# Optimization experiments

Hardware: AMD Instinct MI355X
Metric: run time of the kernel (lower is better)

## Reference

```python
"""One inference step (DEPTH layers) of a hybrid chunk-causal streaming encoder.

Per layer: h = RMSNorm(x); ONE combined input projection h @ w_in whose columns are split among
  * head group A (Conformer convolution module, 512 channels): GLU -> causal depthwise conv (width 31)
    -> LayerNorm over channels -> swish
  * head group B (differential attention, 4 heads, q/k head dim 64 per map, value dim 128):
    softmax(q1 k1^T + bias) - lambda * softmax(q2 k2^T + bias) over the block-causal chunk mask,
    T5 relative-position bias (32 buckets, table shared by all layers), per-head RMSNorm * (1 - lambda_init)
  outputs concatenated over groups -> ONE output projection -> residual add;
then h2 = RMSNorm(x); PEER product-key single-neuron expert retrieval (16384 experts, 8 heads, top-16)
-> residual add. A final RMSNorm closes the trunk.

Inputs:
  x_prompt   (BATCH, SEQ, D_MODEL)            first SEQ frames of BATCH new streams (positions 0..SEQ-1)
  x_sample   (DEC_BATCH, DEC_SEQ, D_MODEL)    next frames of DEC_BATCH running streams (positions PAST_LEN..)
  cache_k    (DEPTH, DEC_BATCH, PAST_LEN, N_HEADS, 2, HEAD_DIM)  cached k1/k2 rows
  cache_v    (DEPTH, DEC_BATCH, PAST_LEN, N_HEADS, V_DIM)        cached value rows
  state_conv (DEPTH, DEC_BATCH, CONV_WIDTH-1, C_CONV)            last GLU outputs feeding the depthwise conv
  + weights.
Returns the tuple
  (y_prompt  (BATCH, SEQ, D_MODEL),
   y_sample  (DEC_BATCH, DEC_SEQ, D_MODEL),
   k_prompt  (DEPTH, BATCH, SEQ, N_HEADS, 2, HEAD_DIM),
   v_prompt  (DEPTH, BATCH, SEQ, N_HEADS, V_DIM),
   conv_prompt (DEPTH, BATCH, CONV_WIDTH-1, C_CONV),
   k_sample  (DEPTH, DEC_BATCH, DEC_SEQ, N_HEADS, 2, HEAD_DIM),
   v_sample  (DEPTH, DEC_BATCH, DEC_SEQ, N_HEADS, V_DIM),
   conv_sample (DEPTH, DEC_BATCH, CONV_WIDTH-1, C_CONV)).
"""
import math
import jax, jax.numpy as jnp
from jax import lax

D_MODEL = 1024
BATCH = 16
SEQ = 2048
DEPTH = 1
DEC_BATCH = 8
DEC_SEQ = 64
PAST_LEN = 2048

CHUNK = 64
D_MIX = D_MODEL
C_CONV = D_MIX // 2
CONV_WIDTH = 31
N_HEADS = 4
HEAD_DIM = (D_MIX - C_CONV) // (2 * N_HEADS)
V_DIM = 2 * HEAD_DIM
QK_WIDTH = N_HEADS * 2 * HEAD_DIM
ATTN_WIDTH = N_HEADS * V_DIM
D_IN = 2 * C_CONV + 2 * QK_WIDTH + ATTN_WIDTH
N_BUCKETS = 32
MAX_DISTANCE = 128
Q_BLOCK = 128
N_KEYS = 128
N_EXPERTS = N_KEYS * N_KEYS
R_HEADS = 8
TOPK = 16
D_QUERY = 256
D_HALF = D_QUERY // 2
PEER_BLOCK = 128
EPS = 1e-6
NEG = -1e30


def _lambda_init(layer):
    return 0.8 - 0.6 * math.exp(-0.3 * layer)


def _rmsnorm(x, g):
    xf = x.astype(jnp.float32)
    y = xf * lax.rsqrt(jnp.mean(xf * xf, axis=-1, keepdims=True) + EPS)
    return (y * g.astype(jnp.float32)).astype(x.dtype)


def _rel_bucket(rel):
    nb = N_BUCKETS // 2
    max_exact = nb // 2
    ret = jnp.where(rel > 0, nb, 0)
    n = jnp.abs(rel)
    nf = jnp.maximum(n, 1).astype(jnp.float32)
    large = max_exact + (jnp.log(nf / max_exact) / math.log(MAX_DISTANCE / max_exact)
                         * (nb - max_exact)).astype(jnp.int32)
    large = jnp.minimum(large, nb - 1)
    return ret + jnp.where(n < max_exact, n, large)


def _project(x, g_mix, w_in):
    B, S, _ = x.shape
    z = _rmsnorm(x, g_mix) @ w_in
    glu_in, q, k, v = jnp.split(z, [2 * C_CONV, 2 * C_CONV + QK_WIDTH, 2 * C_CONV + 2 * QK_WIDTH], axis=-1)
    a = glu_in[..., :C_CONV] * jax.nn.sigmoid(glu_in[..., C_CONV:])
    q = q.reshape(B, S, N_HEADS, 2, HEAD_DIM)
    k = k.reshape(B, S, N_HEADS, 2, HEAD_DIM)
    v = v.reshape(B, S, N_HEADS, V_DIM)
    return a, q, k, v


def _conv_branch(a, left, conv_w, conv_b, ln_g, ln_b):
    padded = jnp.concatenate([left, a], axis=1)
    y = lax.conv_general_dilated(padded, conv_w[:, None, :], window_strides=(1,), padding='VALID',
                                 dimension_numbers=('NWC', 'WIO', 'NWC'), feature_group_count=C_CONV)
    yf = (y + conv_b).astype(jnp.float32)
    mu = jnp.mean(yf, axis=-1, keepdims=True)
    var = jnp.mean((yf - mu) ** 2, axis=-1, keepdims=True)
    yn = (yf - mu) * lax.rsqrt(var + EPS) * ln_g.astype(jnp.float32) + ln_b.astype(jnp.float32)
    return jax.nn.silu(yn).astype(a.dtype), padded[:, -(CONV_WIDTH - 1):]


def _diff_attn(q, k, v, q_pos, k_pos, rel_bias, lam):
    logits = jnp.einsum('bqhmd,bkhmd->bhmqk', q, k).astype(jnp.float32) * (HEAD_DIM ** -0.5)
    bias = jnp.moveaxis(rel_bias[_rel_bucket(k_pos[None, :] - q_pos[:, None])].astype(jnp.float32), -1, 0)
    logits = logits + bias[None, :, None]
    mask = (k_pos[None, :] // CHUNK) <= (q_pos[:, None] // CHUNK)
    p = jax.nn.softmax(jnp.where(mask, logits, NEG), axis=-1)
    attn = p[:, :, 0] - lam * p[:, :, 1]
    return jnp.einsum('bhqk,bkhe->bqhe', attn.astype(v.dtype), v)


def _subln(o, g, lambda_init):
    of = o.astype(jnp.float32)
    y = of * lax.rsqrt(jnp.mean(of * of, axis=-1, keepdims=True) + EPS) * g.astype(jnp.float32)
    y = y * (1.0 - lambda_init)
    B, S = o.shape[:2]
    return y.reshape(B, S, ATTN_WIDTH).astype(o.dtype)


def _peer(h, w_query, sub_keys, peer_u, peer_v):
    B, S, D = h.shape
    T = B * S
    n_blk = -(-T // PEER_BLOCK)
    flat = jnp.pad(h.reshape(T, D), ((0, n_blk * PEER_BLOCK - T), (0, 0))).reshape(n_blk, PEER_BLOCK, D)

    def one_block(xb):
        q = (xb @ w_query).reshape(PEER_BLOCK, R_HEADS, 2, D_HALF)
        s = jnp.einsum('trpd,rpnd->trpn', q, sub_keys).astype(jnp.float32)
        s_top, i_top = lax.top_k(s, TOPK)
        cand = s_top[:, :, 0, :, None] + s_top[:, :, 1, None, :]
        cand_idx = i_top[:, :, 0, :, None] * N_KEYS + i_top[:, :, 1, None, :]
        best, pos = lax.top_k(cand.reshape(PEER_BLOCK, R_HEADS, TOPK * TOPK), TOPK)
        idx = jnp.take_along_axis(cand_idx.reshape(PEER_BLOCK, R_HEADS, TOPK * TOPK), pos, axis=-1)
        gate = jax.nn.softmax(best, axis=-1)
        act = jax.nn.gelu(jnp.einsum('trkd,td->trk', peer_u[idx], xb).astype(jnp.float32), approximate=False)
        coef = (gate * act).astype(xb.dtype)
        return jnp.einsum('trk,trkd->td', coef, peer_v[idx])

    out = lax.map(one_block, flat)
    return out.reshape(n_blk * PEER_BLOCK, D)[:T].reshape(B, S, D)


def setup_inputs(seed: int = 0) -> dict:
    key = jax.random.key(seed)
    ks = jax.random.split(key, 24)
    nrm = lambda k, shape, s: jax.random.normal(k, shape, jnp.float32) * s
    return {
        "x_prompt": nrm(ks[0], (BATCH, SEQ, D_MODEL), 1.0),
        "x_sample": nrm(ks[1], (DEC_BATCH, DEC_SEQ, D_MODEL), 1.0),
        "cache_k": nrm(ks[2], (DEPTH, DEC_BATCH, PAST_LEN, N_HEADS, 2, HEAD_DIM), 1.0),
        "cache_v": nrm(ks[3], (DEPTH, DEC_BATCH, PAST_LEN, N_HEADS, V_DIM), 1.0),
        "state_conv": nrm(ks[4], (DEPTH, DEC_BATCH, CONV_WIDTH - 1, C_CONV), 0.5),
        "g_mix": 1.0 + nrm(ks[5], (DEPTH, D_MODEL), 0.02),
        "w_in": nrm(ks[6], (DEPTH, D_MODEL, D_IN), D_MODEL ** -0.5),
        "conv_w": nrm(ks[7], (DEPTH, CONV_WIDTH, C_CONV), CONV_WIDTH ** -0.5),
        "conv_b": nrm(ks[8], (DEPTH, C_CONV), 0.02),
        "conv_ln_g": 1.0 + nrm(ks[9], (DEPTH, C_CONV), 0.02),
        "conv_ln_b": nrm(ks[10], (DEPTH, C_CONV), 0.02),
        "lambda_q1": nrm(ks[11], (DEPTH, HEAD_DIM), 0.1),
        "lambda_k1": nrm(ks[12], (DEPTH, HEAD_DIM), 0.1),
        "lambda_q2": nrm(ks[13], (DEPTH, HEAD_DIM), 0.1),
        "lambda_k2": nrm(ks[14], (DEPTH, HEAD_DIM), 0.1),
        "subln_g": 1.0 + nrm(ks[15], (DEPTH, V_DIM), 0.02),
        "rel_bias": nrm(ks[16], (N_BUCKETS, N_HEADS), 0.5),
        "w_out": nrm(ks[17], (DEPTH, D_MIX, D_MODEL), D_MIX ** -0.5),
        "g_ffn": 1.0 + nrm(ks[18], (DEPTH, D_MODEL), 0.02),
        "w_query": nrm(ks[19], (DEPTH, D_MODEL, R_HEADS * D_QUERY), D_MODEL ** -0.5),
        "sub_keys": nrm(ks[20], (DEPTH, R_HEADS, 2, N_KEYS, D_HALF), D_HALF ** -0.5),
        "peer_u": nrm(ks[21], (DEPTH, N_EXPERTS, D_MODEL), D_MODEL ** -0.5),
        "peer_v": nrm(ks[22], (DEPTH, N_EXPERTS, D_MODEL), 0.25),
        "g_final": 1.0 + nrm(ks[23], (D_MODEL,), 0.02),
    }


def reference(x_prompt, x_sample, cache_k, cache_v, state_conv, g_mix, w_in, conv_w, conv_b,
              conv_ln_g, conv_ln_b, lambda_q1, lambda_k1, lambda_q2, lambda_k2, subln_g, rel_bias,
              w_out, g_ffn, w_query, sub_keys, peer_u, peer_v, g_final):
    B, S, _ = x_prompt.shape
    Bd, Sd, _ = x_sample.shape
    past = cache_k.shape[2]
    pos_p = jnp.arange(S, dtype=jnp.int32)
    pos_s = past + jnp.arange(Sd, dtype=jnp.int32)
    pos_all = jnp.arange(past + Sd, dtype=jnp.int32)

    xp, xs = x_prompt, x_sample
    kp_l, vp_l, cp_l, ks_l, vs_l, cs_l = [], [], [], [], [], []
    for l in range(DEPTH):
        lam_init = _lambda_init(l)
        lam = (jnp.exp(jnp.sum(lambda_q1[l].astype(jnp.float32) * lambda_k1[l].astype(jnp.float32)))
               - jnp.exp(jnp.sum(lambda_q2[l].astype(jnp.float32) * lambda_k2[l].astype(jnp.float32)))
               + lam_init)

        a_p, q_p, k_p, v_p = _project(xp, g_mix[l], w_in[l])
        zero_left = jnp.zeros((B, CONV_WIDTH - 1, C_CONV), a_p.dtype)
        conv_p, tail_p = _conv_branch(a_p, zero_left, conv_w[l], conv_b[l], conv_ln_g[l], conv_ln_b[l])
        outs = []
        for start in range(0, S, Q_BLOCK):
            stop = start + Q_BLOCK
            outs.append(_diff_attn(q_p[:, start:stop], k_p[:, :stop], v_p[:, :stop],
                                   pos_p[start:stop], pos_p[:stop], rel_bias, lam))
        att_p = _subln(jnp.concatenate(outs, axis=1), subln_g[l], lam_init)
        xp = xp + jnp.concatenate([conv_p, att_p], axis=-1) @ w_out[l]
        xp = xp + _peer(_rmsnorm(xp, g_ffn[l]), w_query[l], sub_keys[l], peer_u[l], peer_v[l])

        a_s, q_s, k_s, v_s = _project(xs, g_mix[l], w_in[l])
        conv_s, tail_s = _conv_branch(a_s, state_conv[l], conv_w[l], conv_b[l], conv_ln_g[l], conv_ln_b[l])
        keys = jnp.concatenate([cache_k[l], k_s], axis=1)
        vals = jnp.concatenate([cache_v[l], v_s], axis=1)
        att_s = _subln(_diff_attn(q_s, keys, vals, pos_s, pos_all, rel_bias, lam), subln_g[l], lam_init)
        xs = xs + jnp.concatenate([conv_s, att_s], axis=-1) @ w_out[l]
        xs = xs + _peer(_rmsnorm(xs, g_ffn[l]), w_query[l], sub_keys[l], peer_u[l], peer_v[l])

        kp_l.append(k_p); vp_l.append(v_p); cp_l.append(tail_p)
        ks_l.append(k_s); vs_l.append(v_s); cs_l.append(tail_s)

    y_prompt = _rmsnorm(xp, g_final)
    y_sample = _rmsnorm(xs, g_final)
    return (y_prompt, y_sample, jnp.stack(kp_l), jnp.stack(vp_l), jnp.stack(cp_l),
            jnp.stack(ks_l), jnp.stack(vs_l), jnp.stack(cs_l))
```

## Files before the change

kernel.hip:

```cpp
#include <hip/hip_runtime.h>
#include <hip/hip_cooperative_groups.h>
#include <cstdio>
#include <cstdint>
#include <cmath>
namespace cg = cooperative_groups;
#define CE_(a, b) do { const float t_ = fmaxf(a, b); b = fminf(a, b); a = t_; } while (0)
#define SORT16_DESC(V, O) do { CE_(V[(O)+0], V[(O)+1]); CE_(V[(O)+2], V[(O)+3]); CE_(V[(O)+0], V[(O)+2]); CE_(V[(O)+1], V[(O)+3]); CE_(V[(O)+1], V[(O)+2]); CE_(V[(O)+4], V[(O)+5]); CE_(V[(O)+6], V[(O)+7]); CE_(V[(O)+4], V[(O)+6]); CE_(V[(O)+5], V[(O)+7]); CE_(V[(O)+5], V[(O)+6]); CE_(V[(O)+0], V[(O)+4]); CE_(V[(O)+2], V[(O)+6]); CE_(V[(O)+2], V[(O)+4]); CE_(V[(O)+1], V[(O)+5]); CE_(V[(O)+3], V[(O)+7]); CE_(V[(O)+3], V[(O)+5]); CE_(V[(O)+1], V[(O)+2]); CE_(V[(O)+3], V[(O)+4]); CE_(V[(O)+5], V[(O)+6]); CE_(V[(O)+8], V[(O)+9]); CE_(V[(O)+10], V[(O)+11]); CE_(V[(O)+8], V[(O)+10]); CE_(V[(O)+9], V[(O)+11]); CE_(V[(O)+9], V[(O)+10]); CE_(V[(O)+12], V[(O)+13]); CE_(V[(O)+14], V[(O)+15]); CE_(V[(O)+12], V[(O)+14]); CE_(V[(O)+13], V[(O)+15]); CE_(V[(O)+13], V[(O)+14]); CE_(V[(O)+8], V[(O)+12]); CE_(V[(O)+10], V[(O)+14]); CE_(V[(O)+10], V[(O)+12]); CE_(V[(O)+9], V[(O)+13]); CE_(V[(O)+11], V[(O)+15]); CE_(V[(O)+11], V[(O)+13]); CE_(V[(O)+9], V[(O)+10]); CE_(V[(O)+11], V[(O)+12]); CE_(V[(O)+13], V[(O)+14]); CE_(V[(O)+0], V[(O)+8]); CE_(V[(O)+4], V[(O)+12]); CE_(V[(O)+4], V[(O)+8]); CE_(V[(O)+2], V[(O)+10]); CE_(V[(O)+6], V[(O)+14]); CE_(V[(O)+6], V[(O)+10]); CE_(V[(O)+2], V[(O)+4]); CE_(V[(O)+6], V[(O)+8]); CE_(V[(O)+10], V[(O)+12]); CE_(V[(O)+1], V[(O)+9]); CE_(V[(O)+5], V[(O)+13]); CE_(V[(O)+5], V[(O)+9]); CE_(V[(O)+3], V[(O)+11]); CE_(V[(O)+7], V[(O)+15]); CE_(V[(O)+7], V[(O)+11]); CE_(V[(O)+3], V[(O)+5]); CE_(V[(O)+7], V[(O)+9]); CE_(V[(O)+11], V[(O)+13]); CE_(V[(O)+1], V[(O)+2]); CE_(V[(O)+3], V[(O)+4]); CE_(V[(O)+5], V[(O)+6]); CE_(V[(O)+7], V[(O)+8]); CE_(V[(O)+9], V[(O)+10]); CE_(V[(O)+11], V[(O)+12]); CE_(V[(O)+13], V[(O)+14]); } while (0)
#define BITONIC16_DESC(V, O) do { CE_(V[(O)+0], V[(O)+8]); CE_(V[(O)+1], V[(O)+9]); CE_(V[(O)+2], V[(O)+10]); CE_(V[(O)+3], V[(O)+11]); CE_(V[(O)+4], V[(O)+12]); CE_(V[(O)+5], V[(O)+13]); CE_(V[(O)+6], V[(O)+14]); CE_(V[(O)+7], V[(O)+15]); CE_(V[(O)+0], V[(O)+4]); CE_(V[(O)+1], V[(O)+5]); CE_(V[(O)+2], V[(O)+6]); CE_(V[(O)+3], V[(O)+7]); CE_(V[(O)+8], V[(O)+12]); CE_(V[(O)+9], V[(O)+13]); CE_(V[(O)+10], V[(O)+14]); CE_(V[(O)+11], V[(O)+15]); CE_(V[(O)+0], V[(O)+2]); CE_(V[(O)+1], V[(O)+3]); CE_(V[(O)+4], V[(O)+6]); CE_(V[(O)+5], V[(O)+7]); CE_(V[(O)+8], V[(O)+10]); CE_(V[(O)+9], V[(O)+11]); CE_(V[(O)+12], V[(O)+14]); CE_(V[(O)+13], V[(O)+15]); CE_(V[(O)+0], V[(O)+1]); CE_(V[(O)+2], V[(O)+3]); CE_(V[(O)+4], V[(O)+5]); CE_(V[(O)+6], V[(O)+7]); CE_(V[(O)+8], V[(O)+9]); CE_(V[(O)+10], V[(O)+11]); CE_(V[(O)+12], V[(O)+13]); CE_(V[(O)+14], V[(O)+15]); } while (0)
namespace pg8 {
#define PG8_LAS __attribute__((address_space(3)))
typedef unsigned short bf16_t;
typedef short bf16x8 __attribute__((ext_vector_type(8)));
typedef float f32x4 __attribute__((ext_vector_type(4)));
typedef unsigned u32x4 __attribute__((ext_vector_type(4)));
constexpr int BM = 256, BK = 64, HALF = 128, HTB = HALF * BK * 2  , STAGE_BYTES = 8 * HTB, NXCD = 8, WGM = 8;

__host__ __device__ __forceinline__ int lds_byte(int r, int c) { const int st = (r >> 4) * 2 + (c >> 5), rr = r & 15, cc = c & 31, ob = rr * 64 + cc * 2; return st * 1024 + (ob ^ (((ob >> 9) & 1) << 5)); }
__host__ __device__ __forceinline__ void stage_rc(int b, int& R, int& C) { const int st = b / 1024, sb = b % 1024, swz = sb ^ (((sb >> 9) & 1) << 5); R = (st >> 1) * 16 + swz / 64; C = (st & 1) * 32 + (swz % 64) / 2; }
__host__ __device__ __forceinline__ int perm32(int rho) { const int n = rho >> 4, i = rho & 15; return 8 * (i >> 2) + 4 * n + (i & 3); }

struct Unit { int pm, pn; };
struct Gemm { const bf16_t* A; const bf16_t* Bt; int M, N, K; };

struct StaticOrder {
// ... 559 lines not shown
    const bf16_t* Vb = kind == 0 ? (const bf16_t*)(p.ws + WS_VP) + (size_t)bb * 2048 * 512 + h * 128 : (const bf16_t*)(p.ws + WS_VS) + (size_t)bb * SKV * 512 + h * 128;
    bf16_t* MIX = (bf16_t*)(p.ws + WS_MIX);
    const int qrow0 = kind == 0 ? bb * 2048 + qblk * 128 : NP + bb * 64;
    const int qpos0 = kind == 0 ? qblk * 128 : 2048;
    const int ntiles = kind == 0 ? 2 * qblk + 2 : 33;
    const int rg = wid & 3, map = wid >> 2, r32 = lane & 31, hi = lane >> 5;
    const bool active = kind == 0 ? true : (rg < 2);
    const int cw = kind == 0 ? 2 * qblk + (rg >> 1) : 32;
    const int qw0 = qpos0 + 32 * rg;
    const int qabs = qw0 + r32;

    bf16x8 qf[4];
    if (active) {
        const bf16_t* qp = Q + (size_t)(qrow0 + 32 * rg + r32) * 512 + h * 128 + map * 64 + 8 * hi;
#pragma unroll
        for (int s = 0; s < 4; ++s) qf[s] = *(const bf16x8*)(qp + 16 * s);
    } else {
#pragma unroll
        for (int s = 0; s < 4; ++s) qf[s] = (bf16x8){0, 0, 0, 0, 0, 0, 0, 0};
    }
    float m = 0.f, l = 0.f;
    f32x16 negm;
#pragma unroll
    for (int r = 0; r < 16; ++r) negm[r] = 0.f;
    f32x16 o[4];
#pragma unroll
    for (int mt = 0; mt < 4; ++mt)
#pragma unroll
        for (int r = 0; r < 16; ++r) o[mt][r] = 0.f;

    const int srow0 = tid >> 4, sch = tid & 15;
    const LAS float* btab = (const LAS float*)(lds + L_BIAS) + h * 320;
    const int vlane = (4 * hi + ((lane & 15) >> 2)) * VPITCH + (16 * ((lane >> 4) & 1) + 4 * (lane & 3)) * 2;
    u32x4 kA[2], vA[2], kB[2], vB[2];
#define ATT_LOAD(KR, VR, T) do { _Pragma("unroll") for (int i_ = 0; i_ < 2; ++i_) { const size_t off_ = (size_t)((T) * 64 + srow0 + 32 * i_) * 512 + sch * 8; KR[i_] = *(const u32x4*)(Kb + off_); VR[i_] = *(const u32x4*)(Vb + off_); } } while (0)
#define ATT_STORE(KR, VR, BUF) do { _Pragma("unroll") for (int i_ = 0; i_ < 2; ++i_) { \
        *(LAS u32x4*)(lds + L_KV + (BUF) * KV_BYTES + (srow0 + 32 * i_) * KPITCH + sch * 16) = KR[i_]; \
        *(LAS u32x4*)(lds + L_KV + (BUF) * KV_BYTES + 64 * KPITCH + (srow0 + 32 * i_) * VPITCH + sch * 16) = VR[i_]; } } while (0)
    auto compute = [&](int t, int buf) {
        const LAS unsigned char* kbuf = lds + L_KV + buf * KV_BYTES;
        const LAS unsigned char* vbuf = kbuf + 64 * KPITCH;
        f32x16 p0, p1;
        const int kabs0 = t * 64;
        const LAS unsigned char* kb = kbuf + r32 * KPITCH + (map * 8 + hi) * 16;
        {
            const bf16x8 a0 = *(const LAS bf16x8*)(kb), a1 = *(const LAS bf16x8*)(kb + 32 * KPITCH);
            if (kabs0 + 63 - qw0 > -128) {
                const LAS float* bt = btab + (kabs0 - qabs + 256 + 4 * hi);
#pragma unroll
                for (int r = 0; r < 16; ++r) { p0[r] = bt[(r & 3) + 8 * (r >> 2)] - m; p1[r] = bt[32 + (r & 3) + 8 * (r >> 2)] - m; }
                p0 = mfma32(a0, qf[0], p0); p1 = mfma32(a1, qf[0], p1);
            } else { p0 = mfma32(a0, qf[0], negm); p1 = mfma32(a1, qf[0], negm); }
        }
#pragma unroll
        for (int s = 1; s < 4; ++s) {
            const bf16x8 a0 = *(const LAS bf16x8*)(kb + s * 32), a1 = *(const LAS bf16x8*)(kb + 32 * KPITCH + s * 32);
            p0 = mfma32(a0, qf[s], p0); p1 = mfma32(a1, qf[s], p1);
        }
        float mx = fmaxf(p0[0], p1[0]);
#pragma unroll
        for (int r = 1; r < 16; ++r) mx = fmaxf(mx, fmaxf(p0[r], p1[r]));
        { const auto rr = __builtin_amdgcn_permlane32_swap(__float_as_uint(mx), __float_as_uint(mx), false, false); mx = fmaxf(__uint_as_float(rr[0]), __uint_as_float(rr[1])); }
        if (__any(mx > 8.f)) {
            const float dl = fmaxf(mx, 0.f);
            m += dl;
            const float alpha = __builtin_amdgcn_exp2f(-dl);
            l *= alpha;
#pragma unroll
            for (int r = 0; r < 16; ++r) { p0[r] -= dl; p1[r] -= dl; negm[r] = -m; }
#pragma unroll
            for (int mt = 0; mt < 4; ++mt)
#pragma unroll
                for (int r = 0; r < 16; ++r) o[mt][r] *= alpha;
        }
        float rs = 0.f;
#pragma unroll
        for (int r = 0; r < 16; ++r) { p0[r] = __builtin_amdgcn_exp2f(p0[r]); p1[r] = __builtin_amdgcn_exp2f(p1[r]); rs += p0[r] + p1[r]; }
        l += rs;
#pragma unroll
        for (int t2 = 0; t2 < 2; ++t2)
#pragma unroll
            for (int s = 0; s < 2; ++s) {
                u32x4 bw;
                if (t2 == 0) { bw.x = cvtpk(p0[8 * s + 0], p0[8 * s + 1]); bw.y = cvtpk(p0[8 * s + 2], p0[8 * s + 3]); bw.z = cvtpk(p0[8 * s + 4], p0[8 * s + 5]); bw.w = cvtpk(p0[8 * s + 6], p0[8 * s + 7]); }
                else { bw.x = cvtpk(p1[8 * s + 0], p1[8 * s + 1]); bw.y = cvtpk(p1[8 * s + 2], p1[8 * s + 3]); bw.z = cvtpk(p1[8 * s + 4], p1[8 * s + 5]); bw.w = cvtpk(p1[8 * s + 6], p1[8 * s + 7]); }
                const bf16x8 B = __builtin_bit_cast(bf16x8, bw);
                const LAS unsigned char* vb = vbuf + vlane + (32 * t2 + 16 * s) * VPITCH;
#pragma unroll
                for (int mt = 0; mt < 4; ++mt) {
                    const s16x4 lo = vtr(vb + mt * 64), hi8 = vtr(vb + mt * 64 + 8 * VPITCH);
                    const bf16x8 A = (bf16x8){lo[0], lo[1], lo[2], lo[3], hi8[0], hi8[1], hi8[2], hi8[3]};
                    o[mt] = mfma32(A, B, o[mt]);
                }
            }
    };
    ATT_LOAD(kA, vA, 0);
    if (ntiles > 1) ATT_LOAD(kB, vB, 1);
    ATT_STORE(kA, vA, 0);
    if (ntiles > 2) ATT_LOAD(kA, vA, 2);
    __syncthreads();
    for (int t = 0; t < ntiles; t += 2) {
        if (t + 1 < ntiles) { ATT_STORE(kB, vB, 1); if (t + 3 < ntiles) ATT_LOAD(kB, vB, t + 3); }
        if (active && t <= cw) compute(t, 0);
        __syncthreads();
        if (t + 1 >= ntiles) break;
        if (t + 2 < ntiles) { ATT_STORE(kA, vA, 0); if (t + 4 < ntiles) ATT_LOAD(kA, vA, t + 4); }
        if (active && t + 1 <= cw) compute(t + 1, 1);
        __syncthreads();
    }
#undef ATT_LOAD
#undef ATT_STORE
    l += __shfl_xor(l, 32);
    const float inv = 1.f / l;
    LAS float* X = (LAS float*)(lds + L_X) + rg * 4096;
    if (active && map == 1) {
        const float sc = -lam * inv;
#pragma unroll
        for (int mt = 0; mt < 4; ++mt)
#pragma unroll
            for (int r = 0; r < 16; ++r) X[(mt * 16 + r) * 64 + lane] = o[mt][r] * sc;
    }
    __syncthreads();
    if (active && map == 0) {
        float ss = 0.f;
#pragma unroll
        for (int mt = 0; mt < 4; ++mt)
#pragma unroll
            for (int r = 0; r < 16; ++r) { const float v = o[mt][r] * inv + X[(mt * 16 + r) * 64 + lane]; o[mt][r] = v; ss += v * v; }
        ss += __shfl_xor(ss, 32);
        const float rsn = 0.8f / sqrtf(ss * (1.f / 128.f) + EPS);
        bf16_t* orow = MIX + (size_t)(qrow0 + 32 * rg + r32) * 1024 + 512 + h * 128;
        const float* sg = p.in[15];
#pragma unroll
        for (int mt = 0; mt < 4; ++mt)
#pragma unroll
            for (int g4 = 0; g4 < 4; ++g4) {
                const int e = 32 * mt + 8 * g4 + 4 * hi;
                const f32x4 gg = *(const f32x4*)(sg + e);
                u32x2 w; w.x = cvtpk(o[mt][4 * g4 + 0] * rsn * gg[0], o[mt][4 * g4 + 1] * rsn * gg[1]); w.y = cvtpk(o[mt][4 * g4 + 2] * rsn * gg[2], o[mt][4 * g4 + 3] * rsn * gg[3]);
                *(u32x2*)(orow + e) = w;
            }
    }
    __syncthreads();
}

__device__ __forceinline__ void unpack8(const u32x4 w, float (&f)[8]) { f[0] = bflo(w.x); f[1] = bfhi(w.x); f[2] = bflo(w.y); f[3] = bfhi(w.y); f[4] = bflo(w.z); f[5] = bfhi(w.z); f[6] = bflo(w.w); f[7] = bfhi(w.w); }
__device__ __forceinline__ void conv_unit(const Params& p, LAS unsigned char* lds, int cu, int tid, int lane, int wid) {
    const bf16_t* A = (const bf16_t*)(p.ws + WS_A);
    bf16_t* MIX = (bf16_t*)(p.ws + WS_MIX);
    const float* cb = p.in[8]; const float* lg = p.in[9]; const float* lb = p.in[10]; const float* st = p.in[4];
    const int row0 = cu * 64;
    const bool isp = row0 < NP;
    const int s0 = isp ? (row0 & 2047) : 0, rbase = row0 - s0, bd = isp ? 0 : ((row0 - NP) >> 6);
    for (int c = tid; c < 94 * 64; c += 512) {
        const int rr = c >> 6, ch = c & 63, sp = s0 - 30 + rr;
        u32x4 v = (u32x4){0u, 0u, 0u, 0u};
        if (sp >= 0) v = *(const u32x4*)(A + (size_t)(rbase + sp) * 512 + ch * 8);
        else if (!isp) { const float* sr = st + ((size_t)bd * 30 + (30 + sp)) * 512 + ch * 8; const f32x4 a0 = *(const f32x4*)sr, a1 = *(const f32x4*)(sr + 4);
            v.x = cvtpk(a0[0], a0[1]); v.y = cvtpk(a0[2], a0[3]); v.z = cvtpk(a1[0], a1[1]); v.w = cvtpk(a1[2], a1[3]); }
        *(LAS u32x4*)(lds + L_CA + rr * 1024 + ch * 16) = v;
    }
    __syncthreads();
    const int c0 = lane * 8;
    float bias8[8], g8[8], b8[8];
    { const f32x4 x0 = *(const f32x4*)(cb + c0), x1 = *(const f32x4*)(cb + c0 + 4), y0 = *(const f32x4*)(lg + c0), y1 = *(const f32x4*)(lg + c0 + 4), z0 = *(const f32x4*)(lb + c0), z1 = *(const f32x4*)(lb + c0 + 4);
#pragma unroll
      for (int q = 0; q < 4; ++q) { bias8[q] = x0[q]; bias8[4 + q] = x1[q]; g8[q] = y0[q]; g8[4 + q] = y1[q]; b8[q] = z0[q]; b8[4 + q] = z1[q]; } }
    for (int grp = 0; grp < 2; ++grp) {
        const int t0 = wid * 8 + grp * 4;
        float acc[4][8];
#pragma unroll
        for (int q = 0; q < 4; ++q)
#pragma unroll
            for (int c = 0; c < 8; ++c) acc[q][c] = bias8[c];
        const LAS unsigned char* ap = lds + L_CA + t0 * 1024 + lane * 16;
        const LAS unsigned char* wp = lds + L_CW + lane * 16;
#pragma unroll 1
        for (int j = 0; j < 31; ++j) {
            float w[8]; unpack8(*(const LAS u32x4*)(wp + j * 1024), w);
#pragma unroll
            for (int q = 0; q < 4; ++q) {
                float a[8]; unpack8(*(const LAS u32x4*)(ap + (j + q) * 1024), a);
#pragma unroll
                for (int c = 0; c < 8; ++c) acc[q][c] += w[c] * a[c];
            }
        }
#pragma unroll
        for (int q = 0; q < 4; ++q) {
            float sm = 0.f;
#pragma unroll
            for (int c = 0; c < 8; ++c) sm += acc[q][c];
            const float mu = wave_total(sm) * (1.f / 512.f);
            float sv = 0.f;
#pragma unroll
            for (int c = 0; c < 8; ++c) { acc[q][c] -= mu; sv += acc[q][c] * acc[q][c]; }
            const float rstd = 1.f / sqrtf(wave_total(sv) * (1.f / 512.f) + EPS);
            float y[8];
#pragma unroll
            for (int c = 0; c < 8; ++c) { y[c] = acc[q][c] * rstd * g8[c] + b8[c]; y[c] = y[c] / (1.f + __expf(-y[c])); }
            u32x4 w; w.x = cvtpk(y[0], y[1]); w.y = cvtpk(y[2], y[3]); w.z = cvtpk(y[4], y[5]); w.w = cvtpk(y[6], y[7]);
            *(u32x4*)(MIX + (size_t)(row0 + t0 + q) * 1024 + c0) = w;
        }
    }
}

constexpr int N_SAMPLE_UNITS = 32, N_PROMPT_UNITS = 1024, N_CONV_UNITS = NT / 64, N_UNITS = N_SAMPLE_UNITS + N_PROMPT_UNITS + N_CONV_UNITS;

__device__ __forceinline__ void phase2(const Params& p, LAS unsigned char* lds, int tid, int lane, int wid, int cidx, int mode) {
    LAS float* bt = (LAS float*)(lds + L_BIAS);
    for (int e = tid; e < 4 * 320; e += 512) { const int hh = e / 320, rel = (e % 320) - 256; bt[e] = (p.in[16][rel_bucket(rel) * 4 + hh] - p.in[16][15 * 4 + hh]) * LOG2E; }
    for (int c = tid; c < 31 * 64; c += 512) {
        const float* wr = p.in[7] + (size_t)c * 8; const f32x4 a0 = *(const f32x4*)wr, a1 = *(const f32x4*)(wr + 4);
        u32x4 v; v.x = cvtpk(a0[0], a0[1]); v.y = cvtpk(a0[2], a0[3]); v.z = cvtpk(a1[0], a1[1]); v.w = cvtpk(a1[2], a1[3]);
        *(LAS u32x4*)(lds + L_CW + c * 16) = v;
    }
    const float d1 = wave_sum(p.in[11][lane] * p.in[12][lane]), d2 = wave_sum(p.in[13][lane] * p.in[14][lane]);
    const float lam = expf(d1) - expf(d2) + 0.2f;
    unsigned* ctr = (unsigned*)(p.ws + WS_CTL) + 64 * cidx;
    volatile LAS unsigned* sw = (volatile LAS unsigned*)(lds + MISC_OFF);
    __syncthreads();
    for (;;) {
        __syncthreads();
        if (tid == 0) sw[0] = atomicAdd(ctr, 1u);
        __syncthreads();
        const int u = (int)sw[0];
        if (u >= N_UNITS) break;
        if (mode == 1 && u >= N_SAMPLE_UNITS + N_PROMPT_UNITS) continue;
        if (mode == 2 && u < N_SAMPLE_UNITS + N_PROMPT_UNITS) continue;
        int tid_ = tid; asm volatile("" : "+v"(tid_));
        if (u < N_SAMPLE_UNITS + N_PROMPT_UNITS) {
            const int v = u - N_SAMPLE_UNITS; const int bh = v & 63; const bool smp = u < N_SAMPLE_UNITS;
            attn_unit(p, lds, smp ? 1 : 0, smp ? (u >> 2) : (bh >> 2), smp ? (u & 3) : (bh & 3), smp ? 0 : 15 - (v >> 6), lam, tid_, tid_ & 63, wid);
        } else conv_unit(p, lds, u - N_SAMPLE_UNITS - N_PROMPT_UNITS, tid_, tid_ & 63, wid);
    }
}
}

template <class F> __device__ __forceinline__ void mini_gemm(const bf16_t* A, const bf16_t* Bt, int N, int lane, int wave, F epi) {
    const int ntasks = 32 * (N / 64), G = gridDim.x;
    const int fr = lane & 15, fq = lane >> 4;
    for (int task = wave * G + (int)blockIdx.x; task < ntasks; task += 8 * G) {
        const int rb = task & 31, cb = task >> 5;
        pg8::f32x4 acc[4];
#pragma unroll
        for (int n = 0; n < 4; ++n) acc[n] = (pg8::f32x4){0.f, 0.f, 0.f, 0.f};
        const bf16_t* ap = A + (size_t)(rb * 16 + fr) * 1024 + 8 * fq;
        const bf16_t* bp = Bt + (size_t)(cb * 64 + fr) * 1024 + 8 * fq;
#pragma unroll 8
        for (int k0 = 0; k0 < 1024; k0 += 32) {
            const bf16x8 a0 = *(const bf16x8*)(ap + k0);
            bf16x8 b[4];
#pragma unroll
            for (int n = 0; n < 4; ++n) b[n] = *(const bf16x8*)(bp + (size_t)n * 16 * 1024 + k0);
#pragma unroll
            for (int n = 0; n < 4; ++n) acc[n] = __builtin_amdgcn_mfma_f32_16x16x32_bf16(b[n], a0, acc[n], 0, 0, 0);
        }
        epi(rb * 16 + fr, cb, fq, acc);
    }
}

__device__ __forceinline__ void phase3b(const Params& p, int lane, int wave) {
    const int gw = blockIdx.x * 8 + wave, NGW = gridDim.x * 8;
    bf16_t* H2 = (bf16_t*)(p.ws + WS_H2);
    for (int m = gw; m < NT; m += 2 * NGW) { const int m2 = m + NGW < NT ? m + NGW : m; rms_row2_bf16(p.out + (size_t)m * DM, p.out + (size_t)m2 * DM, p.in[18], H2 + (size_t)m * DM, H2 + (size_t)m2 * DM, lane); }
}

constexpr int P4B_KPITCH = 272, P4B_K_BYTES = 128 * P4B_KPITCH, P4B_Q_BYTES = 32 * P4B_KPITCH;
static_assert(P4B_K_BYTES + 8 * P4B_Q_BYTES <= RING_BYTES, "P4b LDS map");
__device__ __forceinline__ void phase4b(const Params& p, LAS unsigned char* lds, int tid, int lane, int wave) {
    const bf16_t* QP = (const bf16_t*)(p.ws + WS_QP); const bf16_t* SK = (const bf16_t*)(p.ws + WS_SK);
    float* TK = (float*)(p.ws + WS_TK);
    const int r32 = lane & 31, hi = lane >> 5;
    const int G = gridDim.x;
    for (int rp = blockIdx.x & 15; rp < 16; rp += (G < 16 ? G : 16)) {
        const int nbr = (G - rp + 15) >> 4, member = (int)blockIdx.x >> 4;
        __syncthreads();
        for (int c = tid; c < 128 * 16; c += 512) { const int row = c >> 4, ch = c & 15; *(LAS u32x4*)(lds + row * P4B_KPITCH + ch * 16) = *(const u32x4*)(SK + ((size_t)rp * 128 + row) * 128 + ch * 8); }
        __syncthreads();
        LAS unsigned char* qs = lds + P4B_K_BYTES + wave * P4B_Q_BYTES;
        u32x4 qn[8];
        { const int tg0 = member * 8 + wave;
          if (tg0 < NT / 32) {
#pragma unroll
            for (int i = 0; i < 8; ++i) { const int row = 4 * i + (lane >> 4), ch = lane & 15; qn[i] = *(const u32x4*)(QP + (size_t)(tg0 * 32 + row) * 2048 + rp * 128 + ch * 8); } } }
        for (int tg = member * 8 + wave; tg < NT / 32; tg += nbr * 8) {
            const int t0 = tg * 32;
#pragma unroll
            for (int i = 0; i < 8; ++i) { const int row = 4 * i + (lane >> 4), ch = lane & 15; *(LAS u32x4*)(qs + row * P4B_KPITCH + ch * 16) = qn[i]; }
            { const int tgn = tg + nbr * 8;
              if (tgn < NT / 32) {
#pragma unroll
                for (int i = 0; i < 8; ++i) { const int row = 4 * i + (lane >> 4), ch = lane & 15; qn[i] = *(const u32x4*)(QP + (size_t)(tgn * 32 + row) * 2048 + rp * 128 + ch * 8); } } }
            bf16x8 qf[8];
#pragma unroll
            for (int s = 0; s < 8; ++s) qf[s] = *(const LAS bf16x8*)(qs + r32 * P4B_KPITCH + (2 * s + hi) * 16);
            float v[64];
#pragma unroll
            for (int mt = 0; mt < 4; ++mt) {
                f32x16 S;
#pragma unroll
                for (int r = 0; r < 16; ++r) S[r] = 0.f;
                const LAS unsigned char* kp = lds + (32 * mt + r32) * P4B_KPITCH + hi * 16;
#pragma unroll
                for (int s = 0; s < 8; ++s) S = att::mfma32(*(const LAS bf16x8*)(kp + s * 32), qf[s], S);
#pragma unroll
                for (int r = 0; r < 16; ++r) { const int n = 32 * mt + (r & 3) + 8 * (r >> 2) + 4 * hi; v[mt * 16 + r] = __uint_as_float((__float_as_uint(S[r]) & ~127u) | (unsigned)(127 - n)); }
            }
            SORT16_DESC(v, 0); SORT16_DESC(v, 16); SORT16_DESC(v, 32); SORT16_DESC(v, 48);
#pragma unroll
            for (int i = 0; i < 16; ++i) { v[i] = fmaxf(v[i], v[31 - i]); v[32 + i] = fmaxf(v[32 + i], v[63 - i]); }
            BITONIC16_DESC(v, 0); BITONIC16_DESC(v, 32);
#pragma unroll
            for (int i = 0; i < 16; ++i) v[i] = fmaxf(v[i], v[47 - i]);
            BITONIC16_DESC(v, 0);
            float w[16];
#pragma unroll
            for (int i = 0; i < 16; ++i) w[i] = fmaxf(v[i], __shfl_xor(v[15 - i], 32));
            BITONIC16_DESC(w, 0);
            if (hi == 0) {
                f32x4* dst = (f32x4*)(TK + ((size_t)(t0 + r32) * 16 + rp) * 16);
#pragma unroll
                for (int q = 0; q < 4; ++q) dst[q] = (f32x4){w[4 * q], w[4 * q + 1], w[4 * q + 2], w[4 * q + 3]};
            }
        }
    }
}

__device__ __forceinline__ void phase5a(const Params& p, LAS unsigned char* lds, int tid) {
    const float* TK = (const float*)(p.ws + WS_TK);
    int* IDX = (int*)(p.ws + WS_IDX); float* GATE = (float*)(p.ws + WS_GATE);
    const float NEG_INF = -__builtin_huge_valf();
    LAS unsigned* rec = (LAS unsigned*)(lds + tid * 36);
    for (int item = blockIdx.x * 512 + tid; item < NT * 8; item += gridDim.x * 512) {
        const int tok = item >> 3, r = item & 7;
        const f32x4* pa = (const f32x4*)(TK + ((size_t)tok * 16 + 2 * r) * 16);
        float a[16], b[16];
#pragma unroll
        for (int q = 0; q < 4; ++q) { const f32x4 x = pa[q], y = pa[4 + q];
#pragma unroll
            for (int j = 0; j < 4; ++j) { a[4 * q + j] = x[j]; b[4 * q + j] = y[j]; } }
        float ssum = 0.f;
        { const f32x4* sp = (const f32x4*)((const float*)(p.ws + WS_SSQ) + (size_t)tok * 16);
#pragma unroll
          for (int q = 0; q < 4; ++q) { const f32x4 v4 = sp[q]; ssum += (v4[0] + v4[1]) + (v4[2] + v4[3]); } }
#pragma unroll
        for (int q = 0; q < 4; ++q) {
            unsigned wa = 0u, wb = 0u;
#pragma unroll
            for (int j = 0; j < 4; ++j) { const unsigned ua = __float_as_uint(a[4 * q + j]), ub = __float_as_uint(b[4 * q + j]);
                wa |= (127u - (ua & 127u)) << (8 * j); wb |= (127u - (ub & 127u)) << (8 * j);
                a[4 * q + j] = __uint_as_float(ua & ~127u); b[4 * q + j] = __uint_as_float(ub & ~127u); }
            rec[q] = wa; rec[4 + q] = wb;
        }
        float v[64];
        {
            int c = 0;
// ... 309 lines not shown
```

Baseline: 1.635 ms.

## Restructure depthwise conv to per-channel register sliding window with packed bf16 pairs

Result: no change. 1.617 ms (-1.1%).

```diff
diff --git a/kernel.hip b/kernel.hip
--- a/kernel.hip
+++ b/kernel.hip
@@ -735,6 +735,7 @@
     const int row0 = cu * 64;
     const bool isp = row0 < NP;
     const int s0 = isp ? (row0 & 2047) : 0, rbase = row0 - s0, bd = isp ? 0 : ((row0 - NP) >> 6);
+    __syncthreads();
     for (int c = tid; c < 94 * 64; c += 512) {
         const int rr = c >> 6, ch = c & 63, sp = s0 - 30 + rr;
         u32x4 v = (u32x4){0u, 0u, 0u, 0u};
@@ -744,47 +745,59 @@
         *(LAS u32x4*)(lds + L_CA + rr * 1024 + ch * 16) = v;
     }
     __syncthreads();
-    const int c0 = lane * 8;
-    float bias8[8], g8[8], b8[8];
-    { const f32x4 x0 = *(const f32x4*)(cb + c0), x1 = *(const f32x4*)(cb + c0 + 4), y0 = *(const f32x4*)(lg + c0), y1 = *(const f32x4*)(lg + c0 + 4), z0 = *(const f32x4*)(lb + c0), z1 = *(const f32x4*)(lb + c0 + 4);
-#pragma unroll
-      for (int q = 0; q < 4; ++q) { bias8[q] = x0[q]; bias8[4 + q] = x1[q]; g8[q] = y0[q]; g8[4 + q] = y1[q]; b8[q] = z0[q]; b8[4 + q] = z1[q]; } }
-    for (int grp = 0; grp < 2; ++grp) {
-        const int t0 = wid * 8 + grp * 4;
-        float acc[4][8];
-#pragma unroll
-        for (int q = 0; q < 4; ++q)
-#pragma unroll
-            for (int c = 0; c < 8; ++c) acc[q][c] = bias8[c];
-        const LAS unsigned char* ap = lds + L_CA + t0 * 1024 + lane * 16;
-        const LAS unsigned char* wp = lds + L_CW + lane * 16;
-#pragma unroll 1
-        for (int j = 0; j < 31; ++j) {
-            float w[8]; unpack8(*(const LAS u32x4*)(wp + j * 1024), w);
-#pragma unroll
-            for (int q = 0; q < 4; ++q) {
-                float a[8]; unpack8(*(const LAS u32x4*)(ap + (j + q) * 1024), a);
-#pragma unroll
-                for (int c = 0; c < 8; ++c) acc[q][c] += w[c] * a[c];
+    {
+        const LAS unsigned short* ac = (const LAS unsigned short*)(lds + L_CA) + tid;
+        const LAS unsigned short* wc = (const LAS unsigned short*)(lds + L_CW) + tid;
+        unsigned P[47];
+#pragma unroll
+        for (int k = 0; k < 47; ++k) P[k] = (unsigned)ac[(2 * k) * 512] | ((unsigned)ac[(2 * k + 1) * 512] << 16);
+        unsigned WE[16], WO[16];
+#pragma unroll
+        for (int m = 0; m < 16; ++m) {
+            const unsigned w0 = wc[(2 * m) * 512], w1 = (2 * m + 1 <= 30) ? (unsigned)wc[(2 * m + 1) * 512] : 0u, wm = (m > 0) ? (unsigned)wc[(2 * m - 1) * 512] : 0u;
+            WE[m] = w0 | (w1 << 16);
+            WO[m] = wm | (w0 << 16);
+        }
+        const float bias = cb[tid];
+        __syncthreads();
+        LAS unsigned short* yc = (LAS unsigned short*)(lds + L_CA) + tid;
+#pragma unroll
+        for (int u = 0; u < 32; ++u) {
+            float ye = bias, yo = bias;
+#pragma unroll
+            for (int m = 0; m < 16; ++m) {
+                const unsigned pp = P[u + m];
+                ye += bflo(WE[m]) * bflo(pp) + bfhi(WE[m]) * bfhi(pp);
+                yo += bflo(WO[m]) * bflo(pp) + bfhi(WO[m]) * bfhi(pp);
             }
-        }
-#pragma unroll
-        for (int q = 0; q < 4; ++q) {
-            float sm = 0.f;
-#pragma unroll
-            for (int c = 0; c < 8; ++c) sm += acc[q][c];
+            const unsigned w = cvtpk(ye, yo);
+            yc[(2 * u) * 512] = (unsigned short)(w & 0xffffu); yc[(2 * u + 1) * 512] = (unsigned short)(w >> 16);
+        }
+    }
+    __syncthreads();
+    {
+        const int c0 = lane * 8;
+        float g8[8], b8[8];
+        { const f32x4 y0 = *(const f32x4*)(lg + c0), y1 = *(const f32x4*)(lg + c0 + 4), z0 = *(const f32x4*)(lb + c0), z1 = *(const f32x4*)(lb + c0 + 4);
+#pragma unroll
+          for (int q = 0; q < 4; ++q) { g8[q] = y0[q]; g8[4 + q] = y1[q]; b8[q] = z0[q]; b8[4 + q] = z1[q]; } }
+#pragma unroll 2
+        for (int i = 0; i < 8; ++i) {
+            const int t = wid * 8 + i;
+            float y[8]; unpack8(*(const LAS u32x4*)(lds + L_CA + t * 1024 + lane * 16), y);
+            float sm = 0.f, sq = 0.f;
+#pragma unroll
+            for (int c = 0; c < 8; ++c) { sm += y[c]; sq += y[c] * y[c]; }
             const float mu = wave_total(sm) * (1.f / 512.f);
-            float sv = 0.f;
-#pragma unroll
-            for (int c = 0; c < 8; ++c) { acc[q][c] -= mu; sv += acc[q][c] * acc[q][c]; }
-            const float rstd = 1.f / sqrtf(wave_total(sv) * (1.f / 512.f) + EPS);
-            float y[8];
-#pragma unroll
-            for (int c = 0; c < 8; ++c) { y[c] = acc[q][c] * rstd * g8[c] + b8[c]; y[c] = y[c] / (1.f + __expf(-y[c])); }
+            const float var = fmaxf(wave_total(sq) * (1.f / 512.f) - mu * mu, 0.f);
+            const float rstd = 1.f / sqrtf(var + EPS);
+#pragma unroll
+            for (int c = 0; c < 8; ++c) { y[c] = (y[c] - mu) * rstd * g8[c] + b8[c]; y[c] = y[c] / (1.f + __expf(-y[c])); }
             u32x4 w; w.x = cvtpk(y[0], y[1]); w.y = cvtpk(y[2], y[3]); w.z = cvtpk(y[4], y[5]); w.w = cvtpk(y[6], y[7]);
-            *(u32x4*)(MIX + (size_t)(row0 + t0 + q) * 1024 + c0) = w;
-        }
-    }
+            *(u32x4*)(MIX + (size_t)(row0 + t) * 1024 + c0) = w;
+        }
+    }
+    __syncthreads();
 }
 
 constexpr int N_SAMPLE_UNITS = 32, N_PROMPT_UNITS = 1024, N_CONV_UNITS = NT / 64, N_UNITS = N_SAMPLE_UNITS + N_PROMPT_UNITS + N_CONV_UNITS;
```
